# Kernel optimization log

Measured on AMD Instinct MI355X. Metric: run time of the kernel, lower is better.

## Reference

```python
import math
import jax
import jax.numpy as jnp
from jax import lax

D_MODEL = 1024
BATCH = 16
SEQ = 2048
DEPTH = 2

GRID_W = 64
CTX_LEN = 256
EPS = 1e-6
ROPE_THETA = 10000.0
Q_BLOCK = 128

S5_WIDTH = D_MODEL // 2
S5_GROUP = 16
S5_GROUPS = S5_WIDTH // S5_GROUP
S5_STATE = 64
MLA_HEADS = 4
MLA_NOPE = 128
MLA_ROPE = 64
MLA_V = 128
MLA_Q_RANK = 3 * D_MODEL // 8
MLA_KV_RANK = D_MODEL // 4
RET_HEADS = 4
RET_DK = 128
RET_DV = 128
RET_CHUNK = 128
GQA_HEADS = 4
GQA_KV_HEADS = 2
GQA_HEAD_DIM = 128
FFN_HIDDEN = ((8 * D_MODEL // 3 + 127) // 128) * 128
CONV_W = 3

AB_SIZES = (S5_WIDTH, MLA_Q_RANK, MLA_KV_RANK, MLA_ROPE)
AB_IN = S5_WIDTH + MLA_Q_RANK + MLA_KV_RANK + MLA_ROPE
AB_OUT = S5_WIDTH + MLA_HEADS * MLA_V
CD_SIZES = (RET_HEADS * RET_DK, RET_HEADS * RET_DK, RET_HEADS * RET_DV, RET_HEADS * RET_DV,
            GQA_HEADS * GQA_HEAD_DIM, GQA_KV_HEADS * GQA_HEAD_DIM, GQA_KV_HEADS * GQA_HEAD_DIM)
CD_IN = 2 * RET_HEADS * RET_DK + 2 * RET_HEADS * RET_DV + (GQA_HEADS + 2 * GQA_KV_HEADS) * GQA_HEAD_DIM
CD_OUT = RET_HEADS * RET_DV + GQA_HEADS * GQA_HEAD_DIM


def rmsnorm(x):
    x32 = x.astype(jnp.float32)
    y = x32 * lax.rsqrt(jnp.mean(x32 * x32, axis=-1, keepdims=True) + EPS)
    return y.astype(x.dtype)


def modulate(h, shift, scale):
    return h * (1.0 + scale) + shift


def heads(t, n_heads):
    return t.reshape(t.shape[:2] + (n_heads, -1))


def split_cols(z, sizes):
    cuts, acc = [], 0
    for s in sizes[:-1]:
        acc += s
        cuts.append(acc)
    return jnp.split(z, cuts, axis=-1)


def rope_tables(rows, cols, dim):
    quarter = dim // 4
    inv = ROPE_THETA ** (-jnp.arange(quarter, dtype=jnp.float32) / quarter)
    ang_r = rows.astype(jnp.float32)[:, None] * inv
    ang_c = cols.astype(jnp.float32)[:, None] * inv
    ang = jnp.concatenate([ang_r, ang_r, ang_c, ang_c], axis=-1)
    return jnp.cos(ang), jnp.sin(ang)


def apply_rope(x, cos, sin):
    r1, r2, c1, c2 = jnp.split(x, 4, axis=-1)
    rot = jnp.concatenate([-r2, r1, -c2, c1], axis=-1)
    return (x * cos[:, None, :] + rot * sin[:, None, :]).astype(x.dtype)


def attend(q, k, v):
    s = jnp.einsum('bqgrd,bkgd->bgrqk', q, k).astype(jnp.float32) * (q.shape[-1] ** -0.5)
    p = jax.nn.softmax(s, axis=-1).astype(v.dtype)
    o = jnp.einsum('bgrqk,bkge->bqgre', p, v)
    return o.reshape(o.shape[:2] + (-1,))


def attend_blocked(q, k, v):
    b, n = q.shape[:2]
    qb = jnp.swapaxes(q.reshape((b, n // Q_BLOCK, Q_BLOCK) + q.shape[2:]), 0, 1)
    o = lax.map(lambda qi: attend(qi, k, v), qb)
    return jnp.swapaxes(o, 0, 1).reshape(b, n, -1)


def zoh_power(ar, ai, k):
    mag = jnp.exp(ar * k)
    return mag * jnp.cos(ai * k), mag * jnp.sin(ai * k)


def s5_discretise(lam_re, lam_im, log_step, b_re, b_im):
    lam_re, lam_im = lam_re.astype(jnp.float32), lam_im.astype(jnp.float32)
    dt = jnp.exp(log_step.astype(jnp.float32))[:, None]
    ar, ai = lam_re * dt, lam_im * dt
    lb_re, lb_im = zoh_power(ar, ai, 1.0)
    den = lam_re * lam_re + lam_im * lam_im
    cf_re = ((lb_re - 1.0) * lam_re + lb_im * lam_im) / den
    cf_im = (lb_im * lam_re - (lb_re - 1.0) * lam_im) / den
    b_re, b_im = b_re.astype(jnp.float32), b_im.astype(jnp.float32)
    bb_re = cf_re[..., None] * b_re - cf_im[..., None] * b_im
    bb_im = cf_re[..., None] * b_im + cf_im[..., None] * b_re
    return ar, ai, bb_re, bb_im


def complex_affine_combine(e1, e2):
    a1r, a1i, b1r, b1i = e1
    a2r, a2i, b2r, b2i = e2
    return (a2r * a1r - a2i * a1i, a2r * a1i + a2i * a1r,
            a2r * b1r - a2i * b1i + b2r, a2r * b1i + a2i * b1r + b2i)


def s5_scan(u, disc, s0):
    ar, ai, bb_re, bb_im = disc
    n = u.shape[1]
    bu_re = jnp.einsum('gph,bngh->bngp', bb_re, u)
    bu_im = jnp.einsum('gph,bngh->bngp', bb_im, u)
    lb_re, lb_im = zoh_power(ar, ai, 1.0)
    a_re = jnp.broadcast_to(lb_re, (1, n) + lb_re.shape)
    a_im = jnp.broadcast_to(lb_im, (1, n) + lb_im.shape)
    _, _, s_re, s_im = lax.associative_scan(complex_affine_combine, (a_re, a_im, bu_re, bu_im), axis=1)
    if s0 is not None:
        k = jnp.arange(1, n + 1, dtype=jnp.float32)[:, None, None]
        p_re, p_im = zoh_power(ar, ai, k)
        s0_re, s0_im = s0[0][:, None], s0[1][:, None]
        s_re, s_im = (s_re + p_re * s0_re - p_im * s0_im,
                      s_im + p_re * s0_im + p_im * s0_re)
    return s_re, s_im


def s5_readout(c_re, c_im, s_re, s_im):
    return (jnp.einsum('ghp,bngp->bngh', c_re.astype(jnp.float32), s_re)
            - jnp.einsum('ghp,bngp->bngh', c_im.astype(jnp.float32), s_im))


def s5_mixer(uc, ux, lam_re, lam_im, log_step, b_re, b_im, c_re, c_im, d_skip, w_glu, b_glu, ctx_out):
    dtype = ux.dtype
    uc32 = uc.astype(jnp.float32).reshape(uc.shape[:2] + (S5_GROUPS, S5_GROUP))
    ux32 = ux.astype(jnp.float32).reshape(ux.shape[:2] + (S5_GROUPS, S5_GROUP))
    d32 = d_skip.astype(jnp.float32)
    yx = d32 * ux32
    yc = d32 * uc32 if ctx_out else None
    for d in range(2):
        flip = (lambda t: jnp.flip(t, axis=1)) if d == 1 else (lambda t: t)
        disc = s5_discretise(lam_re[d], lam_im[d], log_step[d], b_re[d], b_im[d])
        sc_re, sc_im = s5_scan(flip(uc32), disc, None)
        sx_re, sx_im = s5_scan(flip(ux32), disc, (sc_re[:, -1], sc_im[:, -1]))
        yx = yx + flip(s5_readout(c_re[d], c_im[d], sx_re, sx_im))
        if ctx_out:
            yc = yc + flip(s5_readout(c_re[d], c_im[d], sc_re, sc_im))

    def glu(y):
        g = jax.nn.gelu(y.reshape(y.shape[:2] + (S5_WIDTH,)))
        return (g * jax.nn.sigmoid(g @ w_glu.astype(jnp.float32) + b_glu.astype(jnp.float32))).astype(dtype)

    return (glu(yc) if ctx_out else None), glu(yx)


def mla_q(cq, g_q, w_uq, rope):
    q = heads((rmsnorm(cq) * g_q) @ w_uq, MLA_HEADS)
    q_nope, q_rope = q[..., :MLA_NOPE], q[..., MLA_NOPE:]
    if rope is not None:
        q_rope = apply_rope(q_rope, *rope)
    return jnp.concatenate([q_nope, q_rope], axis=-1)[:, :, :, None, :]


def mla_kv(ckv, kr, g_kv, w_ukv, rope):
    kv = heads((rmsnorm(ckv) * g_kv) @ w_ukv, MLA_HEADS)
    k_nope, v = kv[..., :MLA_NOPE], kv[..., MLA_NOPE:]
    kr = kr[:, :, None, :]
    if rope is not None:
        kr = apply_rope(kr, *rope)
    kr = jnp.broadcast_to(kr, k_nope.shape[:3] + (MLA_ROPE,))
    return jnp.concatenate([k_nope, kr], axis=-1), v


def mixer_ab(cn, xn, rope, w_in, w_out, lam_re, lam_im, log_step, b_re, b_im, c_re, c_im, d_skip,
             w_glu, b_glu, g_q, w_uq, g_kv, w_ukv, ctx_out):
    uc, cqc, ckvc, krc = split_cols(cn @ w_in, AB_SIZES)
    ux, cqx, ckvx, krx = split_cols(xn @ w_in, AB_SIZES)
    s5_c, s5_x = s5_mixer(uc, ux, lam_re, lam_im, log_step, b_re, b_im, c_re, c_im, d_skip,
                          w_glu, b_glu, ctx_out)
    kc, vc = mla_kv(ckvc, krc, g_kv, w_ukv, None)
    kx, vx = mla_kv(ckvx, krx, g_kv, w_ukv, rope)
    att_x = attend_blocked(mla_q(cqx, g_q, w_uq, rope),
                           jnp.concatenate([kc, kx], axis=1), jnp.concatenate([vc, vx], axis=1))
    yx = jnp.concatenate([s5_x, att_x], axis=-1) @ w_out
    if not ctx_out:
        return None, yx
    att_c = attend(mla_q(cqc, g_q, w_uq, None), kc, vc)
    return jnp.concatenate([s5_c, att_c], axis=-1) @ w_out, yx


def retention_context_states(k, v, lg):
    L = k.shape[1]
    m = jnp.arange(L, dtype=jnp.float32)[:, None]
    w_f = jnp.exp((L - 1.0 - m) * lg[0])
    w_b = jnp.exp(m * lg[1])
    s_f = jnp.einsum('bmhk,bmhv,mh->bhkv', k, v, w_f)
    s_b = jnp.einsum('bmhk,bmhv,mh->bhkv', k, v, w_b)
    return s_f, s_b


def retention_chunkwise(q, k, v, lg, s0):
    b, n, h, _ = q.shape
    c = RET_CHUNK
    nc = n // c
    i = jnp.arange(c, dtype=jnp.float32)
    dist = i[:, None] - i[None, :]
    inner_decay = jnp.where(dist >= 0, jnp.exp(jnp.maximum(dist, 0.0)[None] * lg[:, None, None]), 0.0)
    q_decay = jnp.exp((i[:, None] + 1.0) * lg)
    k_decay = jnp.exp((c - 1.0 - i)[:, None] * lg)
    chunk_decay = jnp.exp(c * lg)

    def chunks(t):
        return jnp.swapaxes(t.reshape(b, nc, c, h, t.shape[-1]), 0, 1)

    def step(s, qkv):
        qc, kc, vc = qkv
        att = jnp.einsum('bihk,bjhk->bhij', qc, kc) * inner_decay
        o = (jnp.einsum('bhij,bjhv->bihv', att, vc)
             + jnp.einsum('bihk,bhkv->bihv', qc, s) * q_decay[:, :, None])
        s = chunk_decay[:, None, None] * s + jnp.einsum('bjhk,bjhv,jh->bhkv', kc, vc, k_decay)
        return s, o

    _, o = lax.scan(step, s0, (chunks(q), chunks(k), chunks(v)))
    return jnp.swapaxes(o, 0, 1).reshape(b, n, h, -1)


def retention_latent(q, k, v, s_f, s_b, lg):
    fwd = retention_chunkwise(q, k, v, lg[0], s_f)
    bwd = retention_chunkwise(jnp.flip(q, 1), jnp.flip(k, 1), jnp.flip(v, 1), lg[1], s_b)
    return fwd + jnp.flip(bwd, 1)


def retention_context(q, k, v, lg):
    L = q.shape[1]
    m = jnp.arange(L, dtype=jnp.float32)
    dist = m[:, None] - m[None, :]
    dec = (jnp.where(dist >= 0, jnp.exp(jnp.maximum(dist, 0.0)[None] * lg[0][:, None, None]), 0.0)
           + jnp.where(dist <= 0, jnp.exp(jnp.maximum(-dist, 0.0)[None] * lg[1][:, None, None]), 0.0))
    att = jnp.einsum('bihk,bjhk->bhij', q, k) * dec
    return jnp.einsum('bhij,bjhv->bihv', att, v)


def retention_output(o, gate):
    b, n = o.shape[:2]
    return rmsnorm(o).reshape(b, n, -1) * jax.nn.silu(gate.astype(jnp.float32))


def mixer_cd(cn, xn, rope, w_in, w_out, decay_logit, g_q, g_k, ctx_out):
    dtype = xn.dtype
    rq_c, rk_c, rv_c, rg_c, gq_c, gk_c, gv_c = split_cols(cn @ w_in, CD_SIZES)
    rq_x, rk_x, rv_x, rg_x, gq_x, gk_x, gv_x = split_cols(xn @ w_in, CD_SIZES)
    lg = jax.nn.log_sigmoid(decay_logit.astype(jnp.float32))
    k_scale = RET_DK ** -0.5
# ... rest of the reference not shown
```

## Files before the change

kernel.hip:

```cpp
#include <hip/hip_runtime.h>
#include <cstdio>
#include <cstdint>

#define LAS __attribute__((address_space(3)))
#define GAS __attribute__((address_space(1)))
typedef unsigned short bf16_t;
typedef short bf16x8 __attribute__((ext_vector_type(8)));
typedef short s16x4 __attribute__((ext_vector_type(4)));
typedef float f32x2 __attribute__((ext_vector_type(2)));
typedef float f32x4 __attribute__((ext_vector_type(4)));
typedef float f32x16 __attribute__((ext_vector_type(16)));
typedef unsigned u32x2 __attribute__((ext_vector_type(2)));
typedef unsigned u32x4 __attribute__((ext_vector_type(4)));
typedef __bf16 bf16x2_t __attribute__((ext_vector_type(2)));

constexpr int TT = 36864;
constexpr int DMODEL = 1024, RB = 2304, NCTX = 256, NLAT = 2048, FFH = 2816, NBLK128 = TT / 128;
constexpr float EPS_N = 1e-6f, LOG2E = 1.4426950408889634f;

__device__ __forceinline__ unsigned pk2(float lo, float hi) { f32x2 v = {lo, hi}; bf16x2_t b = __builtin_convertvector(v, bf16x2_t); return __builtin_bit_cast(unsigned, b); }
__device__ __forceinline__ float bflo(unsigned u) { return __uint_as_float(u << 16); }
__device__ __forceinline__ float bfhi(unsigned u) { return __uint_as_float(u & 0xffff0000u); }
__device__ __forceinline__ float bf1(bf16_t h) { return __uint_as_float(((unsigned)h) << 16); }
__device__ __forceinline__ bf16_t f2bf(float f) { return (bf16_t)(pk2(f, 0.f) & 0xffffu); }
// ... 17 lines not shown
constexpr size_t WS_S5PB = WS_EDGE, WS_S5MR = WS_S5PB + (size_t)32 * 256 * 256 * 2;
static_assert(WS_S5MR + (size_t)32 * 256 * 512 * 2 <= WS_EDGE + 3 * EDGE_ARR, "s5 matrices");
constexpr size_t WS_W = 31 * MiB;
constexpr size_t W_INAB = WS_W, W_OUTAB = W_INAB + 1280 * 1024 * 2, W_GLU = W_OUTAB + 1024 * 1024 * 2, W_UQ = W_GLU + 512 * 512 * 2, W_UKV = W_UQ + 768 * 384 * 2,
                 W_INCD = W_UKV + 1024 * 256 * 2, W_OUTCD = W_INCD + 3072 * 1024 * 2, W_UP = W_OUTCD + 1024 * 1024 * 2, W_DN = W_UP + 2 * (size_t)5632 * 1024 * 2, W_END = W_DN + 2 * (size_t)1024 * 2816 * 2;
static_assert(W_END <= 79 * MiB, "weights");
constexpr size_t WS_HB = 79 * MiB;
constexpr size_t WS_XN = 151 * MiB;
constexpr size_t WS_R = 223 * MiB;
constexpr size_t R_A5 = WS_R, R_CQ = R_A5 + (size_t)32 * 2304 * 512 * 2, R_CKV = R_CQ + (size_t)TT * 384 * 2, R_CAT = WS_R;
constexpr size_t R_Q = WS_R + 117 * MiB, R_K = R_Q + (size_t)TT * 768 * 2, R_V = R_K + (size_t)TT * 768 * 2, R_G = R_CQ, R_END0 = R_V + (size_t)TT * 512 * 2;
constexpr size_t R_HH = WS_R;
constexpr size_t R_CAT1 = WS_R, R_RK = R_CAT1 + (size_t)TT * 1024 * 2, R_RV = R_RK + (size_t)TT * 512 * 2, R_RG = R_RV + (size_t)TT * 512 * 2, R_GK = R_RG + (size_t)TT * 512 * 2, R_GV = R_GK + (size_t)TT * 256 * 2, R_ST = R_GV + (size_t)TT * 256 * 2;
constexpr size_t WS_END = WS_R + 261 * MiB;
static_assert(R_G + (size_t)TT * 512 * 2 <= R_Q && R_CKV + (size_t)TT * 256 * 2 <= R_Q && R_END0 <= WS_END && R_HH + (size_t)TT * FFH * 2 <= WS_END && R_ST + (size_t)16 * 4 * 2 * 8 * 16384 * 2 <= WS_END && WS_END <= 512 * MiB, "ws map");

namespace pg8 {
constexpr int BM = 256, BK = 64, HALF = 128, HTB = HALF * BK * 2, STAGE_BYTES = 8 * HTB, NXCD = 8, WGM = 8;
__host__ __device__ __forceinline__ int lds_byte(int r, int c) { const int st = (r >> 4) * 2 + (c >> 5), rr = r & 15, cc = c & 31, ob = rr * 64 + cc * 2; return st * 1024 + (ob ^ (((ob >> 9) & 1) << 5)); }
__host__ __device__ __forceinline__ void stage_rc(int b, int& R, int& C) { const int st = b / 1024, sb = b % 1024, swz = sb ^ (((sb >> 9) & 1) << 5); R = (st >> 1) * 16 + swz / 64; C = (st & 1) * 32 + (swz % 64) / 2; }
__host__ __device__ __forceinline__ int perm32(int rho) { const int n = rho >> 4, i = rho & 15; return 8 * (i >> 2) + 4 * n + (i & 3); }
struct Unit { int pm, pn; };
struct Gemm { const bf16_t* A; const bf16_t* Bt; int K; int lda; };
struct StaticOrder {
    int nM, nN, nwg, G, c;
    __host__ __device__ void init(int nM_, int nN_, int G_, int c_) { nM = nM_; nN = nN_; nwg = nM * nN; G = G_; c = c_; }
    __host__ __device__ bool next(int i, Unit& u) const {
        const long L = (long)i * G + c; if (L >= nwg) return false;
        int wgid = (int)L; { const int q = nwg / NXCD, r = nwg % NXCD, xcd = wgid % NXCD, off = wgid / NXCD; wgid = (xcd < r ? xcd * (q + 1) : r * (q + 1) + (xcd - r) * q) + off; }
        const int nig = WGM * nN, gid = wgid / nig, fm = gid * WGM, gsz = (nM - fm) < WGM ? (nM - fm) : WGM;
        u.pm = fm + ((wgid % nig) % gsz); u.pn = (wgid % nig) / gsz; return true;
    }
};
template <class Epi, class Sched, bool APERM>
__device__ __forceinline__ void gemm_phase(LAS unsigned char* lds, const Gemm g, const Sched& S, const Epi& E) {
    const int tid = threadIdx.x, wid = __builtin_amdgcn_readfirstlane(tid >> 6), lane = tid & 63, wr = wid >> 2, wc = wid & 3, fr = lane & 15, fq = lane >> 4;
    const int K = g.K, nt = K / BK, lda = g.lda;
    unsigned voffA[2], voffB[2];
#pragma unroll
    for (int i = 0; i < 2; ++i) { int R, C; stage_rc(tid * 16 + i * 8192, R, C); const int Rb = (R & ~31) + perm32(R & 31);
        const int Ra = APERM ? (128 * (R >> 6) + 8 * (R & 15) + ((R >> 4) & 3)) : R;
        voffA[i] = (unsigned)(Ra * lda + C) * 2u; voffB[i] = (unsigned)(Rb * K + C) * 2u; }
    const size_t kstep = (size_t)(BK * 2);
    const size_t hstepB = (size_t)HALF * K * 2, hstepA = APERM ? (size_t)4 * lda * 2 : (size_t)HALF * lda * 2;
    const size_t tstep = (size_t)256 * K * 2, tstepA = (size_t)256 * lda * 2;
    const unsigned ldsw = (unsigned)wid * 1024u;
    const int aoff = lds_byte(wr * 64 + fr, fq * 8), boff = lds_byte(wc * 32 + fr, fq * 8);
#define PG8_SA(b, h) (((b) * 2 + (h)) * HTB)
#define PG8_SB(b, h) ((4 + (b) * 2 + (h)) * HTB)
#define PG8_STAGE(bufoff, gbase, voff) do { _Pragma("unroll") for (int _i = 0; _i < 2; ++_i) \
        __builtin_amdgcn_global_load_lds((const unsigned*)((const char*)(gbase) + (voff)[_i]), (LAS unsigned*)(lds + (bufoff) + ldsw + _i * 8192), 16, 0, 0); } while (0)
#define PG8_LDA(dst, b, h) do { _Pragma("unroll") for (int m = 0; m < 4; ++m) _Pragma("unroll") for (int k = 0; k < 2; ++k) dst[m][k] = *(const LAS bf16x8*)(lds + PG8_SA(b, h) + aoff + m * 2048 + k * 1024); } while (0)
#define PG8_LDB(dst, b, h) do { _Pragma("unroll") for (int n = 0; n < 2; ++n) _Pragma("unroll") for (int k = 0; k < 2; ++k) dst[n][k] = *(const LAS bf16x8*)(lds + PG8_SB(b, h) + boff + n * 2048 + k * 1024); } while (0)
#define PG8_MMA(ai, bj, At, Bt) do { __builtin_amdgcn_s_setprio(1); _Pragma("unroll") for (int m = 0; m < 4; ++m) _Pragma("unroll") for (int n = 0; n < 2; ++n) _Pragma("unroll") for (int k = 0; k < 2; ++k) \
        acc[ai][bj][m][n] = __builtin_amdgcn_mfma_f32_16x16x32_bf16(Bt[n][k], At[m][k], acc[ai][bj][m][n], 0, 0, 0); __builtin_amdgcn_s_setprio(0); } while (0)
#define PG8_WAIT_V(n) asm volatile("s_waitcnt vmcnt(" #n ")" ::: "memory")
#define PG8_WAIT_L(n) asm volatile("s_waitcnt lgkmcnt(" #n ")" ::: "memory")
#define PG8_BAR __builtin_amdgcn_s_barrier()
#define PG8_SCHED __builtin_amdgcn_sched_barrier(0)
    Unit cur, nxt; int ui = 0;
    if (!S.next(0, cur)) return;
    f32x4 acc[2][2][4][2];
#pragma unroll
    for (int a = 0; a < 2; ++a)
#pragma unroll
        for (int b = 0; b < 2; ++b)
#pragma unroll
            for (int m = 0; m < 4; ++m)
#pragma unroll
                for (int n = 0; n < 2; ++n) acc[a][b][m][n] = (f32x4){0.f, 0.f, 0.f, 0.f};
    bf16x8 At[4][2], B0[2][2], B1[2][2];
    const char* cA = (const char*)g.A + (size_t)cur.pm * tstepA; const char* cB = (const char*)g.Bt + (size_t)cur.pn * tstep;
    if constexpr (Epi::PREFETCH) E.prefetch(cur, 0);
    PG8_STAGE(PG8_SB(0, 0), cB, voffB); PG8_STAGE(PG8_SB(0, 1), cB + hstepB, voffB); PG8_STAGE(PG8_SA(0, 0), cA, voffA); PG8_STAGE(PG8_SA(0, 1), cA + hstepA, voffA);
    if (wr == 1) PG8_BAR;
    PG8_WAIT_V(2); PG8_BAR;
    PG8_STAGE(PG8_SB(1, 0), cB + kstep, voffB); PG8_STAGE(PG8_SA(1, 0), cA + kstep, voffA); PG8_STAGE(PG8_SB(1, 1), cB + hstepB + kstep, voffB);
    PG8_WAIT_V(6); PG8_BAR;
    for (;;) {
        const bool has_next = S.next(ui + 1, nxt);
        const char* nA = has_next ? (const char*)g.A + (size_t)nxt.pm * tstepA : cA; const char* nB = has_next ? (const char*)g.Bt + (size_t)nxt.pn * tstep : cB;
        for (int t = 0; t < nt; t += 2) {
            const bool last = (t == nt - 2);
            const char* a1 = cA + (size_t)(t + 1) * kstep;
            const char* a2 = last ? nA : cA + (size_t)(t + 2) * kstep; const char* b2 = last ? nB : cB + (size_t)(t + 2) * kstep;
            const char* a3 = a2 + kstep; const char* b3 = b2 + kstep;
            PG8_LDB(B0, 0, 0); PG8_LDB(B1, 0, 1); PG8_SCHED; PG8_LDA(At, 0, 0); PG8_STAGE(PG8_SA(1, 1), a1 + hstepA, voffA);
            PG8_WAIT_V(8); PG8_WAIT_L(0); PG8_BAR; PG8_MMA(0, 0, At, B0); PG8_MMA(0, 1, At, B1); PG8_BAR; PG8_SCHED;
            PG8_LDA(At, 0, 1); PG8_STAGE(PG8_SB(0, 0), b2, voffB); PG8_STAGE(PG8_SB(0, 1), b2 + hstepB, voffB); PG8_STAGE(PG8_SA(0, 0), a2, voffA);
            PG8_WAIT_V(8); PG8_WAIT_L(0); PG8_BAR; PG8_MMA(1, 0, At, B0); PG8_MMA(1, 1, At, B1); PG8_BAR; PG8_SCHED;
            PG8_LDB(B0, 1, 0); PG8_LDB(B1, 1, 1); PG8_SCHED; PG8_LDA(At, 1, 0); PG8_STAGE(PG8_SA(0, 1), a2 + hstepA, voffA);
            PG8_WAIT_V(8); PG8_WAIT_L(0); PG8_BAR; PG8_MMA(0, 0, At, B0); PG8_MMA(0, 1, At, B1); PG8_BAR; PG8_SCHED;
            PG8_LDA(At, 1, 1); PG8_STAGE(PG8_SB(1, 0), b3, voffB); PG8_STAGE(PG8_SB(1, 1), b3 + hstepB, voffB); PG8_STAGE(PG8_SA(1, 0), a3, voffA);
            PG8_WAIT_V(8); PG8_WAIT_L(0); PG8_BAR; PG8_MMA(1, 0, At, B0); PG8_MMA(1, 1, At, B1); PG8_BAR; PG8_SCHED;
        }
        if (wr == 0) PG8_BAR;
        if constexpr (Epi::PREFETCH) { if (has_next) E.prefetch(nxt, (ui + 1) & 1); }
        E(acc, cur, wr, wc, fr, fq, ui & 1);
        if (!has_next) break;
#pragma unroll
        for (int a = 0; a < 2; ++a)
#pragma unroll
            for (int b = 0; b < 2; ++b)
#pragma unroll
                for (int m = 0; m < 4; ++m)
#pragma unroll
                    for (int n = 0; n < 2; ++n) acc[a][b][m][n] = (f32x4){0.f, 0.f, 0.f, 0.f};
        cur = nxt; cA = nA; cB = nB; ++ui;
        if (wr == 1) PG8_BAR;
    }
    PG8_WAIT_V(0);
    PG8_BAR;
#undef PG8_SA
#undef PG8_SB
#undef PG8_STAGE
#undef PG8_LDA
#undef PG8_LDB
#undef PG8_MMA
#undef PG8_WAIT_V
// ... 138 lines not shown
                    for (int m = 0; m < 4; ++m) { const size_t off = (size_t)(ai * 128 + m * 16 + rloc0) * DMODEL + c0; f32x4 h0, h1;
                        if (first) { h0 = *(const f32x4*)(hi_ + off); h1 = *(const f32x4*)(hi_ + off + 4); }
                        else { const u32x4 hw = *(const u32x4*)(HB + off); h0 = (f32x4){bflo(hw.x), bfhi(hw.x), bflo(hw.y), bfhi(hw.y)}; h1 = (f32x4){bflo(hw.z), bfhi(hw.z), bflo(hw.w), bfhi(hw.w)}; }
                        store8(HB + off, h0 + g0 * acc[ai][bj][m][0], h1 + g1 * acc[ai][bj][m][1]); }
            }
        } else if (UPK) {
            bf16_t* HH = (bf16_t*)(ws + R_HH); float* EP = (float*)(ws + WS_EDGE); float* EG = EP + EDGE_ARR / 4; float* EA = EG + EDGE_ARR / 4;
            const int jc = u.pn * 128 + wc * 32 + 8 * fq;
            float w0[8], w1[8], w2[8], cbv[8], pvv[8], nxx[8]; const LAS float* cl = scr + buf * 512 + wc * 32 + 8 * fq;
#pragma unroll
            for (int c = 0; c < 8; ++c) { w0[c] = cl[c]; w1[c] = cl[128 + c]; w2[c] = cl[256 + c]; cbv[c] = cl[384 + c];
                const float pv_ = __shfl_up(acc[1][0][3][c >> 2][c & 3], 1, 16), nx_ = __shfl_down(acc[0][0][0][c >> 2][c & 3], 1, 16);
                pvv[c] = fr == 0 ? 0.f : pv_; nxx[c] = fr == 15 ? 0.f : nx_; }
            const size_t tok0 = (size_t)u.pm * 256 + wr * 128 + 8 * fr; const int blk = 2 * u.pm + wr;
#pragma unroll
            for (int ai = 0; ai < 2; ++ai)
#pragma unroll
                for (int m = 0; m < 4; ++m) {
                    const int idx = 4 * ai + m; float hv[8], av[8], gv[8];
#pragma unroll
                    for (int c = 0; c < 8; ++c) { const int n = c >> 2, jj = c & 3;
                        const float cur = acc[ai][0][m][n][jj];
                        const float prev = idx == 0 ? pvv[c] : (m > 0 ? acc[ai][0][m - 1][n][jj] : acc[0][0][3][n][jj]);
                        const float next = idx == 7 ? nxx[c] : (m < 3 ? acc[ai][0][m + 1][n][jj] : acc[1][0][0][n][jj]);
                        const float cv = cbv[c] + w0[c] * prev + w1[c] * cur + w2[c] * next;
                        av[c] = cur; gv[c] = acc[ai][1][m][n][jj]; hv[c] = cv; }
                    const bool edge0 = (idx == 0 && fr == 0), edge1 = (idx == 7 && fr == 15);
                    if (edge0 || edge1) { const size_t eo = ((size_t)blk * 2 + (edge1 ? 1 : 0)) * FFH + jc;
#pragma unroll
                        for (int c = 0; c < 8; ++c) { EP[eo + c] = hv[c]; EG[eo + c] = gv[c]; EA[eo + c] = av[c]; }
                    } else { f32x4 o0, o1;
#pragma unroll
                        for (int c = 0; c < 4; ++c) { o0[c] = gelu_t(hv[c]) * gv[c]; o1[c] = gelu_t(hv[4 + c]) * gv[4 + c]; }
                        store8(HH + (tok0 + idx) * FFH + jc, o0, o1); }
                }
        } else if (!UPK && kind == EK_S5E) {
            float* E = (float*)(ws + WS_XN);
#pragma unroll
            for (int bj = 0; bj < 2; ++bj)
#pragma unroll
                for (int ai = 0; ai < 2; ++ai)
#pragma unroll
                    for (int m = 0; m < 4; ++m) { float* d = E + ((size_t)u.pm * 256 + ai * 128 + m * 16 + rloc0) * 256 + bj * 128 + wc * 32 + 8 * fq;
                        *(f32x4*)d = acc[ai][bj][m][0]; *(f32x4*)(d + 4) = acc[ai][bj][m][1]; }
        } else if (!UPK && kind == EK_S5Y) {
            bf16_t* G = (bf16_t*)(ws + R_G); const int g = u.pn, j9 = u.pm - 9 * g;
#pragma unroll
            for (int bj = 0; bj < 2; ++bj) { const int n0 = bj * 128 + wc * 32 + 8 * fq, t = n0 >> 4, h0 = n0 & 15;
#pragma unroll
                for (int ai = 0; ai < 2; ++ai)
#pragma unroll
                    for (int m = 0; m < 4; ++m) { const int cr = j9 * 256 + ai * 128 + m * 16 + rloc0, b = cr / 144, c = cr - b * 144;
                        f32x4 v0 = acc[ai][bj][m][0], v1 = acc[ai][bj][m][1];
#pragma unroll
                        for (int q = 0; q < 4; ++q) { v0[q] = gelu_t(v0[q]); v1[q] = gelu_t(v1[q]); }
                        store8(G + ((size_t)b * RB + 16 * c + t) * 512 + 16 * g + h0, v0, v1); } }
        } else if (!UPK && kind == EK_INCD) {
            const int pn = u.pn; const int grp = pn < 2 ? 0 : pn < 4 ? 1 : pn < 6 ? 2 : pn < 8 ? 3 : pn < 10 ? 4 : pn == 10 ? 5 : 6;
            const bool roped = (grp == 0 || grp == 1 || grp == 4 || grp == 5), hnorm = (grp == 4 || grp == 5);
            bf16_t* CAT1 = (bf16_t*)(ws + R_CAT1); const float* cs = (const float*)(ws + WS_R128C); const float* sn = (const float*)(ws + WS_R128S);
            float rs[2][2][4];
            if (hnorm) {
#pragma unroll
                for (int bj = 0; bj < 2; ++bj)
#pragma unroll
                    for (int ai = 0; ai < 2; ++ai)
#pragma unroll
// ... 451 lines not shown

__device__ __forceinline__ int wt_src(int map, int n, int Nsrc) {
  if (map == 1) { const bool roped = (n < 1024) || (n >= 2048 && n < 2816); if (!roped) return n; const int hb = n & ~127, dp = n & 127; return hb + (dp & 64) + ((dp & 1) ? 32 : 0) + ((dp & 63) >> 1); }
  if (map == 2) { const int pn = n >> 8, bj = (n >> 7) & 1, jj = n & 127; return bj * FFH + 128 * pn + jj; }
  return n < Nsrc ? n : -1;
}
__device__ __forceinline__ void wt_item(const float* W, int K, int Nsrc, int Ndst, bf16_t* WT, int map, const float* kscale, LAS float* scr, int item, int lane) {
  const int nblk = Ndst / 32, kb = item / nblk, nb = item % nblk, k0 = 64 * kb, n0 = 32 * nb;
  const int src = wt_src(map, n0 + (lane & 31), Nsrc);
  float wv[32];
  const float* Wp = W + (size_t)(k0 + (lane >> 5)) * Nsrc + (src >= 0 ? src : 0);
#pragma unroll
  for (int i = 0; i < 32; ++i) wv[i] = Wp[(size_t)(2 * i) * Nsrc];
#pragma unroll
  for (int i = 0; i < 32; ++i) { const int kk = 2 * i + (lane >> 5); float v = src >= 0 ? wv[i] : 0.f; if (kscale) v *= kscale[k0 + kk]; scr[kk * 33 + (lane & 31)] = v; }
  asm volatile("s_waitcnt lgkmcnt(0)" ::: "memory");
  const int c = lane & 7;
#pragma unroll
  for (int j = 0; j < 4; ++j) { const int n = (lane >> 3) + 8 * j; const LAS float* s = scr + (8 * c) * 33 + n;
    u32x4 o; o.x = pk2(s[0 * 33], s[1 * 33]); o.y = pk2(s[2 * 33], s[3 * 33]); o.z = pk2(s[4 * 33], s[5 * 33]); o.w = pk2(s[6 * 33], s[7 * 33]);
    *(u32x4*)(WT + (size_t)(n0 + n) * K + k0 + 8 * c) = o; }
  asm volatile("s_waitcnt lgkmcnt(0)" ::: "memory");
}
__device__ __forceinline__ const float* hrow_ptr(const float* hc, const float* hl, int row) { const int b = row / RB, pos = row - b * RB; return pos < NCTX ? hc + ((size_t)b * NCTX + pos) * DMODEL : hl + ((size_t)b * NLAT + pos - NCTX) * DMODEL; }

__device__ __forceinline__ void fixup_tile(unsigned char* ws, const float* cw, int pm, int l, int tid) {
  bf16_t* HH = (bf16_t*)(ws + R_HH); const float* EP = (const float*)(ws + WS_EDGE); const float* EG = EP + EDGE_ARR / 4; const float* EA = EG + EDGE_ARR / 4;
#pragma unroll 11
  for (int it = 0; it < 22; ++it) { const int idx = tid + it * (NWAVES * 64); const int e4 = idx / FFH, j = idx - e4 * FFH, blk = 2 * pm + (e4 >> 1), e = e4 & 1, bi = blk % 18; const size_t i = ((size_t)blk * 2 + e) * FFH + j;
    if (l == 1 && bi < 2) continue;
    float cv = EP[i];
    if (e == 0) { if (!(bi == 0 || bi == 2)) cv += cw[j] * EA[((size_t)(blk - 1) * 2 + 1) * FFH + j]; }
    else { if (!(bi == 1 || bi == 17)) cv += cw[2 * FFH + j] * EA[((size_t)(blk + 1) * 2 + 0) * FFH + j]; }
    HH[((size_t)blk * 128 + (e ? 127 : 0)) * FFH + j] = f2bf(gelu_t(cv) * EG[i]); }
}
__device__ __forceinline__ void norm_rows(unsigned char* ws, const float* x, const float* ctx, bool first, int l, int which, int sel, int w0, int wstride, int lane) {
  const float* MODS = (const float*)(ws + WS_MODS); const bf16_t* HB = (const bf16_t*)(ws + WS_HB); bf16_t* XN = (bf16_t*)(ws + WS_XN);
  const int nrows = sel == 0 ? TT : sel == 1 ? 16 * NLAT : 16 * NCTX;
  for (int i = w0; i < nrows; i += wstride) {
    int b, pos; if (sel == 0) { b = i / RB; pos = i - b * RB; } else if (sel == 1) { b = i >> 11; pos = NCTX + (i & 2047); } else { b = i >> 8; pos = i & 255; }
    const int row = b * RB + pos;
    const float* md = MODS + ((size_t)l * 17 + (pos < NCTX ? 16 : b)) * 6144 + which * 3 * 1024;
    f32x4 v[4]; float ss = 0.f;
    if (first) { const float* hr = hrow_ptr(ctx, x, row);
#pragma unroll
      for (int j = 0; j < 4; ++j) v[j] = *(const f32x4*)(hr + lane * 4 + 256 * j); }
    else { const bf16_t* hr = HB + (size_t)row * 1024;
#pragma unroll
      for (int j = 0; j < 4; ++j) { const u32x2 w = *(const u32x2*)(hr + lane * 4 + 256 * j); v[j] = (f32x4){bflo(w.x), bfhi(w.x), bflo(w.y), bfhi(w.y)}; } }
#pragma unroll
    for (int j = 0; j < 4; ++j) ss += (v[j][0] * v[j][0] + v[j][1] * v[j][1]) + (v[j][2] * v[j][2] + v[j][3] * v[j][3]);
    const float rs = rsqrtf(wave_sum64(ss) * (1.f / 1024.f) + EPS_N);
#pragma unroll
    for (int j = 0; j < 4; ++j) { const f32x4 sh = *(const f32x4*)(md + lane * 4 + 256 * j), sc = *(const f32x4*)(md + 1024 + lane * 4 + 256 * j);
      const f32x4 o = v[j] * rs * (sc + 1.f) + sh; u32x2 w; w.x = pk2(o[0], o[1]); w.y = pk2(o[2], o[3]); *(u32x2*)(XN + (size_t)row * 1024 + lane * 4 + 256 * j) = w; }
  }
}
struct SchedCtx { int c; __device__ __forceinline__ bool next(int i, pg8::Unit& u) const { if (i > 0) return false; u.pm = 9 * (c >> 2); u.pn = c & 3; return true; } };
template <int ph> __device__ __forceinline__ void run_phase(const MArgs& a, unsigned char* lds, int tid, int lane, int wave, int G, int bx, int vcu) {
  LAS unsigned char* L = (LAS unsigned char*)lds; unsigned char* ws = a.ws;
  const float* x = a.in[0]; const float* ctx = a.in[2];
  float* MODS = (float*)(ws + WS_MODS); const bf16_t* HB = (const bf16_t*)(ws + WS_HB);
  const int gw = vcu * NWAVES + wave, NGW = G * NWAVES;
  if (ph == 0) {
    if (bx < 192) {
      LAS float* cond = (LAS float*)L; LAS float* red = (LAS float*)(L + 17 * 1024 * 4);
      for (int i = tid; i < 17 * 1024; i += NWAVES * 64) { const int r = i >> 10, k = i & 1023; const float v = r < 16 ? a.in[1][r * 1024 + k] : a.in[3][k]; cond[i] = v / (1.f + __expf(-v)); }
// ... 52 lines not shown
    }
    {
      LAS float* scr = (LAS float*)(L + wave * 16384);
      int base = 0;
#define WT_MAT(Wp, K_, Nsrc_, Ndst_, dst_, map_, ks_) do { const int ni = ((K_) / 64) * ((Ndst_) / 32); int it0 = gw - (base % NGW); if (it0 < 0) it0 += NGW; \
        for (int it = it0; it < ni; it += NGW) wt_item((Wp), (K_), (Nsrc_), (Ndst_), (bf16_t*)(ws + (dst_)), (map_), (ks_), scr, it, lane); base += ni; } while (0)
      WT_MAT(a.in[6], 1024, 1216, 1280, W_INAB, 0, (const float*)nullptr);
      WT_MAT(a.in[7], 1024, 1024, 1024, W_OUTAB, 0, (const float*)nullptr);
      WT_MAT(a.in[16], 512, 512, 512, W_GLU, 0, (const float*)nullptr);
      WT_MAT(a.in[19], 384, 768, 768, W_UQ, 0, a.in[18]);
      WT_MAT(a.in[21], 256, 1024, 1024, W_UKV, 0, a.in[20]);
      WT_MAT(a.in[27], 1024, 5632, 5632, W_UP, 2, (const float*)nullptr);
      WT_MAT(a.in[30], 2816, 1024, 1024, W_DN, 0, (const float*)nullptr);
#undef WT_MAT
    }
    { const int gt = vcu * 512 + tid, NT_ = G * 512;
      float* c64 = (float*)(ws + WS_R64C); float* s64 = (float*)(ws + WS_R64S); float* c128 = (float*)(ws + WS_R128C); float* s128 = (float*)(ws + WS_R128S);
      for (int i = gt; i < 2048 * 32; i += NT_) { const int t = i >> 5, j = i & 31, ii = j & 15; const float inv = powf(10000.f, -(float)ii / 16.f), pos = j < 16 ? (float)(t >> 6) : (float)(t & 63);
        float sv, cv; sincosf(pos * inv, &sv, &cv); c64[i] = cv; s64[i] = sv; }
      for (int i = gt; i < 2048 * 64; i += NT_) { const int t = i >> 6, j = i & 63, ii = j & 31; const float inv = powf(10000.f, -(float)ii / 32.f), pos = j < 32 ? (float)(t >> 6) : (float)(t & 63);
        float sv, cv; sincosf(pos * inv, &sv, &cv); c128[i] = cv; s128[i] = sv; }
    }
  } else if (ph == 1) {
    norm_rows(ws, x, ctx, true, 0, 0, 0, gw, NGW, lane);
  } else if (ph == 16) {
    norm_rows(ws, x, ctx, false, 1, 1, 1, gw, NGW, lane);
  } else if (ph == 24 || ph == 26) {
    norm_rows(ws, x, ctx, false, ph == 24 ? 0 : 1, ph == 24 ? 1 : 0, 2, gw, NGW, lane);
  } else if (ph == 23 || ph == 25) {
    if (bx < 64) {
      Epi<false> E{}; E.ws = ws; E.scr = (LAS float*)(L + SCR_OFF); E.kind = EK_RES; E.gate = MODS + (ph == 23 ? 2 : 5) * 1024; E.hin_c = ph == 23 ? ctx : nullptr; E.hin_l = ph == 23 ? x : nullptr;
      SchedCtx S; S.c = bx;
      if (ph == 23) { pg8::Gemm g{(const bf16_t*)(ws + R_CAT), (const bf16_t*)(ws + W_OUTAB), 1024, 1024}; pg8::gemm_phase<Epi<false>, SchedCtx, false>(L, g, S, E); }
      else { pg8::Gemm g{(const bf16_t*)(ws + R_HH), (const bf16_t*)(ws + W_DN), 2816, 2816}; pg8::gemm_phase<Epi<false>, SchedCtx, false>(L, g, S, E); }
    } else {
      const int gw2 = (bx - 64) * NWAVES + wave, NGW2 = (G - 64) * NWAVES;
      norm_rows(ws, x, ctx, false, ph == 23 ? 0 : 1, ph == 23 ? 1 : 0, 1, gw2, NGW2, lane);
      if (ph == 25) {
        LAS float* scr = (LAS float*)(L + wave * 16384); int base = 0;
#define WT_MAT(Wp, K_, Nsrc_, Ndst_, dst_, map_, ks_) do { const int ni = ((K_) / 64) * ((Ndst_) / 32); int it0 = gw2 - (base % NGW2); if (it0 < 0) it0 += NGW2; \
          for (int it = it0; it < ni; it += NGW2) wt_item((Wp), (K_), (Nsrc_), (Ndst_), (bf16_t*)(ws + (dst_)), (map_), (ks_), scr, it, lane); base += ni; } while (0)
        WT_MAT(a.in[22], 1024, 3072, 3072, W_INCD, 1, (const float*)nullptr);
        WT_MAT(a.in[23], 1024, 1024, 1024, W_OUTCD, 0, (const float*)nullptr);
        WT_MAT(a.in[27] + (size_t)1024 * 5632, 1024, 5632, 5632, W_UP + (size_t)5632 * 1024 * 2, 2, (const float*)nullptr);
        WT_MAT(a.in[30] + (size_t)2816 * 1024, 2816, 1024, 1024, W_DN + (size_t)1024 * 2816 * 2, 0, (const float*)nullptr);
#undef WT_MAT
      }
    }
  } else if (ph == 2 || ph == 7 || ph == 9 || ph == 11 || ph == 13 || ph == 15 || ph == 17 || ph == 19) {
    const int l = ph >= 12 ? 1 : 0;
    if (ph == 9 || ph == 17) {
      Epi<true> E{}; E.kind = EK_UP; E.ws = ws; E.scr = (LAS float*)(L + SCR_OFF); E.cw = a.in[28] + (size_t)l * 3 * FFH; E.cb = a.in[29] + (size_t)l * FFH;
      pg8::Gemm g{(const bf16_t*)(ws + WS_XN), (const bf16_t*)(ws + W_UP + (size_t)l * 5632 * 1024 * 2), 1024, 1024};
      if (ph == 9) { SchedFull S; S.so.init(144, 22, G, bx); pg8::gemm_phase<Epi<true>, SchedFull, true>(L, g, S, E); }
      else { SchedLat S; S.so.init(128, 22, G, bx); pg8::gemm_phase<Epi<true>, SchedLat, true>(L, g, S, E); }
    } else {
      Epi<false> E{}; E.ws = ws; E.scr = (LAS float*)(L + SCR_OFF);
      if (ph == 2) { E.kind = EK_INAB; pg8::Gemm g{(const bf16_t*)(ws + WS_XN), (const bf16_t*)(ws + W_INAB), 1024, 1024}; SchedFull S; S.so.init(144, 5, G, bx); pg8::gemm_phase<Epi<false>, SchedFull, false>(L, g, S, E); }
      else if (ph == 13) { E.kind = EK_INCD; E.gq = a.in[25]; E.gk = a.in[26]; pg8::Gemm g{(const bf16_t*)(ws + WS_XN), (const bf16_t*)(ws + W_INCD), 1024, 1024};
        SchedInCd S; S.so.init(128, 12, G, bx); S.G = G; S.c = bx; pg8::gemm_phase<Epi<false>, SchedInCd, false>(L, g, S, E); }
      else {
        E.kind = EK_RES; const int which = (ph == 11 || ph == 19) ? 1 : 0; E.gate = MODS + (size_t)l * 17 * 6144 + (which * 3 + 2) * 1024;
        E.hin_c = ph == 7 ? ctx : nullptr; E.hin_l = ph == 7 ? x : nullptr;
        if (ph == 7) { pg8::Gemm g{(const bf16_t*)(ws + R_CAT), (const bf16_t*)(ws + W_OUTAB), 1024, 1024}; SchedLat S; S.so.init(128, 4, G, bx); pg8::gemm_phase<Epi<false>, SchedLat, false>(L, g, S, E); }
        else if (ph == 11) { pg8::Gemm g{(const bf16_t*)(ws + R_HH), (const bf16_t*)(ws + W_DN), 2816, 2816}; SchedLat S; S.so.init(128, 4, G, bx); pg8::gemm_phase<Epi<false>, SchedLat, false>(L, g, S, E); }
        else if (ph == 15) { pg8::Gemm g{(const bf16_t*)(ws + R_CAT1), (const bf16_t*)(ws + W_OUTCD), 1024, 1024}; SchedLat S; S.so.init(128, 4, G, bx); pg8::gemm_phase<Epi<false>, SchedLat, false>(L, g, S, E); }
        else { pg8::Gemm g{(const bf16_t*)(ws + R_HH), (const bf16_t*)(ws + W_DN + (size_t)1024 * 2816 * 2), 2816, 2816}; SchedLat S; S.so.init(128, 4, G, bx); pg8::gemm_phase<Epi<false>, SchedLat, false>(L, g, S, E); }
      }
    }
  } else if (ph == 3) {
    Epi<false> E{}; E.ws = ws; E.scr = (LAS float*)(L + SCR_OFF);
    { E.kind = EK_S5E; pg8::Gemm g{(const bf16_t*)(ws + R_A5), (const bf16_t*)(ws + WS_S5PB), 256, 512}; SchedS5 S; S.G = G; S.c = bx; pg8::gemm_phase<Epi<false>, SchedS5, false>(L, g, S, E); }
    { E.kind = EK_Q; pg8::Gemm g{(const bf16_t*)(ws + R_CQ), (const bf16_t*)(ws + W_UQ), 384, 384}; SchedFull S; S.so.init(144, 3, G, bx); pg8::gemm_phase<Epi<false>, SchedFull, false>(L, g, S, E); }
    { E.kind = EK_KV; pg8::Gemm g{(const bf16_t*)(ws + R_CKV), (const bf16_t*)(ws + W_UKV), 256, 256}; SchedFull S; S.so.init(144, 4, G, bx); pg8::gemm_phase<Epi<false>, SchedFull, false>(L, g, S, E); }
  } else if (ph == 4) {
    for (int w = gw; w < 1024; w += NGW) s5_chunk_scan(ws, w & 31, (w >> 5) & 15, w >> 9, lane);
  } else if (ph == 5) {
    Epi<false> E{}; E.ws = ws; E.scr = (LAS float*)(L + SCR_OFF); E.kind = EK_S5Y;
    pg8::Gemm g{(const bf16_t*)(ws + R_A5), (const bf16_t*)(ws + WS_S5MR), 512, 512}; SchedS5 S; S.G = G; S.c = bx; pg8::gemm_phase<Epi<false>, SchedS5, false>(L, g, S, E);
  } else if (ph == 6) {
    const bf16_t* Q = (const bf16_t*)(ws + R_Q); const bf16_t* Kb = (const bf16_t*)(ws + R_K); const bf16_t* Vb = (const bf16_t*)(ws + R_V); bf16_t* CAT = (bf16_t*)(ws + R_CAT);
#pragma unroll 1
    for (int k = 0; k < 2; ++k) { const int u = vcu + 256 * k, bh = u >> 3, qb = u & 7, b = bh >> 2, h = bh & 3; const size_t r0 = (size_t)b * RB + NCTX + 256 * qb;
      att::attn_unit<192, 0, 0, 768, 768, 512, 1024, 0>(Q + r0 * 768 + 192 * h, Kb + (size_t)b * RB * 768 + 192 * h, Vb + (size_t)b * RB * 512 + 128 * h, CAT + r0 * 1024 + 512 + 128 * h, RB, (char*)lds, 0, 0.f, 0.f, nullptr); }
    if (vcu >= 64 && vcu < 128) { const int bh = vcu - 64, b = bh >> 2, h = bh & 3; const size_t r0 = (size_t)b * RB;
      att::attn_unit<192, 0, 0, 768, 768, 512, 1024, 0>(Q + r0 * 768 + 192 * h, Kb + r0 * 768 + 192 * h, Vb + r0 * 512 + 128 * h, CAT + r0 * 1024 + 512 + 128 * h, NCTX, (char*)lds, 0, 0.f, 0.f, nullptr); }
    Epi<false> E{}; E.ws = ws; E.scr = (LAS float*)(L + SCR_OFF); E.kind = EK_GLU; E.bglu = a.in[17];
    pg8::Gemm g{(const bf16_t*)(ws + R_G), (const bf16_t*)(ws + W_GLU), 512, 512}; SchedFull S; S.so.init(144, 2, G, bx); pg8::gemm_phase<Epi<false>, SchedFull, false>(L, g, S, E);
  } else if (ph == 10 || ph == 18) {
    const int l = ph == 18 ? 1 : 0; const float* cw = a.in[28] + (size_t)l * 3 * FFH; bf16_t* HH = (bf16_t*)(ws + R_HH);
    const float* EP = (const float*)(ws + WS_EDGE); const float* EG = EP + EDGE_ARR / 4; const float* EA = EG + EDGE_ARR / 4;
    for (int i = vcu * 512 + tid; i < NBLK128 * 2 * FFH; i += G * 512) { const int j = i % FFH, be = i / FFH, e = be & 1, blk = be >> 1, bi = blk % 18;
      if (l == 1 && bi < 2) continue;
      float cv = EP[i];
      if (e == 0) { if (!(bi == 0 || bi == 2)) cv += cw[j] * EA[((size_t)(blk - 1) * 2 + 1) * FFH + j]; }
      else { if (!(bi == 1 || bi == 17)) cv += cw[2 * FFH + j] * EA[((size_t)(blk + 1) * 2 + 0) * FFH + j]; }
      HH[((size_t)blk * 128 + (e ? 127 : 0)) * FFH + j] = f2bf(gelu_t(cv) * EG[i]); }
  } else if (ph == 14) {
    bf16_t* CAT1 = (bf16_t*)(ws + R_CAT1); const bf16_t* RK = (const bf16_t*)(ws + R_RK); const bf16_t* RV = (const bf16_t*)(ws + R_RV); const bf16_t* RG = (const bf16_t*)(ws + R_RG);
    const bf16_t* GK = (const bf16_t*)(ws + R_GK); const bf16_t* GV = (const bf16_t*)(ws + R_GV);
    { const int bh = vcu >> 2, dir = (vcu >> 1) & 1, hf = vcu & 1, b = bh >> 2, h = bh & 3; const float dl = a.in[24][dir * 4 + h];
      const float l2 = __uint_as_float(__builtin_amdgcn_readfirstlane(__float_as_uint(-log1pf(expf(-dl)) * LOG2E)));
      att::ret_state_unit(RK + (size_t)b * RB * 512 + 128 * h, RV + (size_t)b * RB * 512 + 128 * h, (bf16_t*)(ws + R_ST) + (size_t)(bh * 2 + dir) * 8 * 16384, dir, hf, l2, (char*)lds); }
#pragma unroll 1
    for (int k = 0; k < 2; ++k) { const int u = vcu + 256 * k, bh = u >> 3, qb = u & 7, b = bh >> 2, h = bh & 3; const size_t r0 = (size_t)b * RB + NCTX + 256 * qb, rb = (size_t)b * RB;
      att::attn_unit<128, 0, 1, 1024, 256, 256, 1024, 0>(CAT1 + r0 * 1024 + 512 + 128 * h, GK + rb * 256 + 128 * (h >> 1), GV + rb * 256 + 128 * (h >> 1), CAT1 + r0 * 1024 + 512 + 128 * h, RB, (char*)lds, 0, 0.f, 0.f, nullptr); }
  } else if (ph == 22) {
    bf16_t* CAT1 = (bf16_t*)(ws + R_CAT1); const bf16_t* RK = (const bf16_t*)(ws + R_RK); const bf16_t* RV = (const bf16_t*)(ws + R_RV); const bf16_t* RG = (const bf16_t*)(ws + R_RG); const bf16_t* ST = (const bf16_t*)(ws + R_ST);
#pragma unroll 1
    for (int k = 0; k < 2; ++k) { const int u = vcu + 256 * k, bh = u >> 3, qb = u & 7, b = bh >> 2, h = bh & 3; const size_t r0 = (size_t)b * RB + NCTX + 256 * qb;
      const float dl_f = a.in[24][h], dl_b = a.in[24][4 + h]; const float lf2 = __uint_as_float(__builtin_amdgcn_readfirstlane(__float_as_uint(-log1pf(expf(-dl_f)) * LOG2E))), lb2 = __uint_as_float(__builtin_amdgcn_readfirstlane(__float_as_uint(-log1pf(expf(-dl_b)) * LOG2E)));
      att::ret_out_unit(CAT1 + r0 * 1024 + 128 * h, RK + r0 * 512 + 128 * h, RV + r0 * 512 + 128 * h, ST + ((size_t)(bh * 2 + 0) * 8 + qb) * 16384, ST + ((size_t)(bh * 2 + 1) * 8 + qb) * 16384, RG + r0 * 512 + 128 * h, lf2, lb2, (char*)lds); }
  } else if (ph == 20) {
    const float* gf = a.in[31];
    for (int row = gw; row < 16 * NLAT; row += NGW) { const bf16_t* hr = HB + ((size_t)(row >> 11) * RB + NCTX + (row & 2047)) * 1024; float* orow = a.out + (size_t)row * 1024;
      f32x4 v[4]; float ss = 0.f;
#pragma unroll
      for (int j = 0; j < 4; ++j) { const u32x2 w = *(const u32x2*)(hr + lane * 4 + 256 * j); v[j] = (f32x4){bflo(w.x), bfhi(w.x), bflo(w.y), bfhi(w.y)}; ss += (v[j][0] * v[j][0] + v[j][1] * v[j][1]) + (v[j][2] * v[j][2] + v[j][3] * v[j][3]); }
      const float rs = rsqrtf(wave_sum64(ss) * (1.f / 1024.f) + EPS_N);
#pragma unroll
      for (int j = 0; j < 4; ++j) *(f32x4*)(orow + lane * 4 + 256 * j) = v[j] * rs * *(const f32x4*)(gf + lane * 4 + 256 * j); }
  }
}

__global__ void __launch_bounds__(NWAVES * 64, 2) mega_fwd(MArgs a) {
  extern __shared__ __attribute__((aligned(16))) unsigned char lds[];
  LAS unsigned char* L = (LAS unsigned char*)lds;
  volatile LAS unsigned* MISC = (volatile LAS unsigned*)(L + MISC_OFF);
  const int tid = threadIdx.x, lane = tid & 63, wave = __builtin_amdgcn_readfirstlane(tid >> 6);
  const int G = gridDim.x, bx = blockIdx.x, vcu = (G % 8 == 0) ? (bx % 8) * (G / 8) + bx / 8 : bx;
// ... 33 lines not shown
```

Before: 2.726 ms.

## Store FFN hidden activations in K-blocked layout for down-projection GEMM

The gated FFN hidden tensor HH moves from row-major (token, 2816) to a blocked layout of 32-column panels, each contiguous over all tokens. The up-projection epilogue and the conv-edge fixup write into this layout, and the down-projection GEMM gains an ABLK mode that addresses A with per-panel strides. The aim is to make the epilogue stores and the A-tile loads more contiguous. The cost is extra template complexity, and every producer of HH must agree on the new layout.

```diff
diff --git a/kernel.hip b/kernel.hip
--- a/kernel.hip
+++ b/kernel.hip
@@ -73,7 +73,7 @@
         u.pm = fm + ((wgid % nig) % gsz); u.pn = (wgid % nig) / gsz; return true;
     }
 };
-template <class Epi, class Sched, bool APERM>
+template <class Epi, class Sched, bool APERM, bool ABLK = false>
 __device__ __forceinline__ void gemm_phase(LAS unsigned char* lds, const Gemm g, const Sched& S, const Epi& E) {
     const int tid = threadIdx.x, wid = __builtin_amdgcn_readfirstlane(tid >> 6), lane = tid & 63, wr = wid >> 2, wc = wid & 3, fr = lane & 15, fq = lane >> 4;
     const int K = g.K, nt = K / BK, lda = g.lda;
@@ -81,10 +81,10 @@
 #pragma unroll
     for (int i = 0; i < 2; ++i) { int R, C; stage_rc(tid * 16 + i * 8192, R, C); const int Rb = (R & ~31) + perm32(R & 31);
         const int Ra = APERM ? (128 * (R >> 6) + 8 * (R & 15) + ((R >> 4) & 3)) : R;
-        voffA[i] = (unsigned)(Ra * lda + C) * 2u; voffB[i] = (unsigned)(Rb * K + C) * 2u; }
-    const size_t kstep = (size_t)(BK * 2);
-    const size_t hstepB = (size_t)HALF * K * 2, hstepA = APERM ? (size_t)4 * lda * 2 : (size_t)HALF * lda * 2;
-    const size_t tstep = (size_t)256 * K * 2, tstepA = (size_t)256 * lda * 2;
+        voffA[i] = ABLK ? (unsigned)(((C >> 5) * TT + Ra) * 32 + (C & 31)) * 2u : (unsigned)(Ra * lda + C) * 2u; voffB[i] = (unsigned)(Rb * K + C) * 2u; }
+    const size_t kstep = (size_t)(BK * 2), kstepA = ABLK ? (size_t)2 * TT * 32 * 2 : kstep;
+    const size_t hstepB = (size_t)HALF * K * 2, hstepA = ABLK ? (size_t)HALF * 32 * 2 : APERM ? (size_t)4 * lda * 2 : (size_t)HALF * lda * 2;
+    const size_t tstep = (size_t)256 * K * 2, tstepA = ABLK ? (size_t)256 * 32 * 2 : (size_t)256 * lda * 2;
     const unsigned ldsw = (unsigned)wid * 1024u;
     const int aoff = lds_byte(wr * 64 + fr, fq * 8), boff = lds_byte(wc * 32 + fr, fq * 8);
 #define PG8_SA(b, h) (((b) * 2 + (h)) * HTB)
@@ -116,16 +116,16 @@
     PG8_STAGE(PG8_SB(0, 0), cB, voffB); PG8_STAGE(PG8_SB(0, 1), cB + hstepB, voffB); PG8_STAGE(PG8_SA(0, 0), cA, voffA); PG8_STAGE(PG8_SA(0, 1), cA + hstepA, voffA);
     if (wr == 1) PG8_BAR;
     PG8_WAIT_V(2); PG8_BAR;
-    PG8_STAGE(PG8_SB(1, 0), cB + kstep, voffB); PG8_STAGE(PG8_SA(1, 0), cA + kstep, voffA); PG8_STAGE(PG8_SB(1, 1), cB + hstepB + kstep, voffB);
+    PG8_STAGE(PG8_SB(1, 0), cB + kstep, voffB); PG8_STAGE(PG8_SA(1, 0), cA + kstepA, voffA); PG8_STAGE(PG8_SB(1, 1), cB + hstepB + kstep, voffB);
     PG8_WAIT_V(6); PG8_BAR;
     for (;;) {
         const bool has_next = S.next(ui + 1, nxt);
         const char* nA = has_next ? (const char*)g.A + (size_t)nxt.pm * tstepA : cA; const char* nB = has_next ? (const char*)g.Bt + (size_t)nxt.pn * tstep : cB;
         for (int t = 0; t < nt; t += 2) {
             const bool last = (t == nt - 2);
-            const char* a1 = cA + (size_t)(t + 1) * kstep;
-            const char* a2 = last ? nA : cA + (size_t)(t + 2) * kstep; const char* b2 = last ? nB : cB + (size_t)(t + 2) * kstep;
-            const char* a3 = a2 + kstep; const char* b3 = b2 + kstep;
+            const char* a1 = cA + (size_t)(t + 1) * kstepA;
+            const char* a2 = last ? nA : cA + (size_t)(t + 2) * kstepA; const char* b2 = last ? nB : cB + (size_t)(t + 2) * kstep;
+            const char* a3 = a2 + kstepA; const char* b3 = b2 + kstep;
             PG8_LDB(B0, 0, 0); PG8_LDB(B1, 0, 1); PG8_SCHED; PG8_LDA(At, 0, 0); PG8_STAGE(PG8_SA(1, 1), a1 + hstepA, voffA);
             PG8_WAIT_V(8); PG8_WAIT_L(0); PG8_BAR; PG8_MMA(0, 0, At, B0); PG8_MMA(0, 1, At, B1); PG8_BAR; PG8_SCHED;
             PG8_LDA(At, 0, 1); PG8_STAGE(PG8_SB(0, 0), b2, voffB); PG8_STAGE(PG8_SB(0, 1), b2 + hstepB, voffB); PG8_STAGE(PG8_SA(0, 0), a2, voffA);
@@ -330,7 +330,7 @@
                     } else { f32x4 o0, o1;
 #pragma unroll
                         for (int c = 0; c < 4; ++c) { o0[c] = gelu_t(hv[c]) * gv[c]; o1[c] = gelu_t(hv[4 + c]) * gv[4 + c]; }
-                        store8(HH + (tok0 + idx) * FFH + jc, o0, o1); }
+                        store8(HH + ((size_t)(u.pn * 4 + wc) * TT + tok0 + idx) * 32 + 8 * fq, o0, o1); }
                 }
         } else if (!UPK && kind == EK_S5E) {
             float* E = (float*)(ws + WS_XN);
@@ -848,7 +848,7 @@
     float cv = EP[i];
     if (e == 0) { if (!(bi == 0 || bi == 2)) cv += cw[j] * EA[((size_t)(blk - 1) * 2 + 1) * FFH + j]; }
     else { if (!(bi == 1 || bi == 17)) cv += cw[2 * FFH + j] * EA[((size_t)(blk + 1) * 2 + 0) * FFH + j]; }
-    HH[((size_t)blk * 128 + (e ? 127 : 0)) * FFH + j] = f2bf(gelu_t(cv) * EG[i]); }
+    HH[((size_t)(j >> 5) * TT + (size_t)blk * 128 + (e ? 127 : 0)) * 32 + (j & 31)] = f2bf(gelu_t(cv) * EG[i]); }
 }
 __device__ __forceinline__ void norm_rows(unsigned char* ws, const float* x, const float* ctx, bool first, int l, int which, int sel, int w0, int wstride, int lane) {
   const float* MODS = (const float*)(ws + WS_MODS); const bf16_t* HB = (const bf16_t*)(ws + WS_HB); bf16_t* XN = (bf16_t*)(ws + WS_XN);
@@ -967,7 +967,7 @@
       Epi<false> E{}; E.ws = ws; E.scr = (LAS float*)(L + SCR_OFF); E.kind = EK_RES; E.gate = MODS + (ph == 23 ? 2 : 5) * 1024; E.hin_c = ph == 23 ? ctx : nullptr; E.hin_l = ph == 23 ? x : nullptr;
       SchedCtx S; S.c = bx;
       if (ph == 23) { pg8::Gemm g{(const bf16_t*)(ws + R_CAT), (const bf16_t*)(ws + W_OUTAB), 1024, 1024}; pg8::gemm_phase<Epi<false>, SchedCtx, false>(L, g, S, E); }
-      else { pg8::Gemm g{(const bf16_t*)(ws + R_HH), (const bf16_t*)(ws + W_DN), 2816, 2816}; pg8::gemm_phase<Epi<false>, SchedCtx, false>(L, g, S, E); }
+      else { pg8::Gemm g{(const bf16_t*)(ws + R_HH), (const bf16_t*)(ws + W_DN), 2816, 2816}; pg8::gemm_phase<Epi<false>, SchedCtx, false, true>(L, g, S, E); }
     } else {
       const int gw2 = (bx - 64) * NWAVES + wave, NGW2 = (G - 64) * NWAVES;
       norm_rows(ws, x, ctx, false, ph == 23 ? 0 : 1, ph == 23 ? 1 : 0, 1, gw2, NGW2, lane);
@@ -998,9 +998,9 @@
         E.kind = EK_RES; const int which = (ph == 11 || ph == 19) ? 1 : 0; E.gate = MODS + (size_t)l * 17 * 6144 + (which * 3 + 2) * 1024;
         E.hin_c = ph == 7 ? ctx : nullptr; E.hin_l = ph == 7 ? x : nullptr;
         if (ph == 7) { pg8::Gemm g{(const bf16_t*)(ws + R_CAT), (const bf16_t*)(ws + W_OUTAB), 1024, 1024}; SchedLat S; S.so.init(128, 4, G, bx); pg8::gemm_phase<Epi<false>, SchedLat, false>(L, g, S, E); }
-        else if (ph == 11) { pg8::Gemm g{(const bf16_t*)(ws + R_HH), (const bf16_t*)(ws + W_DN), 2816, 2816}; SchedLat S; S.so.init(128, 4, G, bx); pg8::gemm_phase<Epi<false>, SchedLat, false>(L, g, S, E); }
+        else if (ph == 11) { pg8::Gemm g{(const bf16_t*)(ws + R_HH), (const bf16_t*)(ws + W_DN), 2816, 2816}; SchedLat S; S.so.init(128, 4, G, bx); pg8::gemm_phase<Epi<false>, SchedLat, false, true>(L, g, S, E); }
         else if (ph == 15) { pg8::Gemm g{(const bf16_t*)(ws + R_CAT1), (const bf16_t*)(ws + W_OUTCD), 1024, 1024}; SchedLat S; S.so.init(128, 4, G, bx); pg8::gemm_phase<Epi<false>, SchedLat, false>(L, g, S, E); }
-        else { pg8::Gemm g{(const bf16_t*)(ws + R_HH), (const bf16_t*)(ws + W_DN + (size_t)1024 * 2816 * 2), 2816, 2816}; SchedLat S; S.so.init(128, 4, G, bx); pg8::gemm_phase<Epi<false>, SchedLat, false>(L, g, S, E); }
+        else { pg8::Gemm g{(const bf16_t*)(ws + R_HH), (const bf16_t*)(ws + W_DN + (size_t)1024 * 2816 * 2), 2816, 2816}; SchedLat S; S.so.init(128, 4, G, bx); pg8::gemm_phase<Epi<false>, SchedLat, false, true>(L, g, S, E); }
       }
     }
   } else if (ph == 3) {
@@ -1030,7 +1030,7 @@
       float cv = EP[i];
       if (e == 0) { if (!(bi == 0 || bi == 2)) cv += cw[j] * EA[((size_t)(blk - 1) * 2 + 1) * FFH + j]; }
       else { if (!(bi == 1 || bi == 17)) cv += cw[2 * FFH + j] * EA[((size_t)(blk + 1) * 2 + 0) * FFH + j]; }
-      HH[((size_t)blk * 128 + (e ? 127 : 0)) * FFH + j] = f2bf(gelu_t(cv) * EG[i]); }
+      HH[((size_t)(j >> 5) * TT + (size_t)blk * 128 + (e ? 127 : 0)) * 32 + (j & 31)] = f2bf(gelu_t(cv) * EG[i]); }
   } else if (ph == 14) {
     bf16_t* CAT1 = (bf16_t*)(ws + R_CAT1); const bf16_t* RK = (const bf16_t*)(ws + R_RK); const bf16_t* RV = (const bf16_t*)(ws + R_RV); const bf16_t* RG = (const bf16_t*)(ws + R_RG);
     const bf16_t* GK = (const bf16_t*)(ws + R_GK); const bf16_t* GV = (const bf16_t*)(ws + R_GV);
```

Result: no change. 2.711 ms (-0.6%).
